# Kernel tuning notes

Measured on AMD Instinct MI355X. Metric: run time of the kernel, lower is better.

Reference implementation:

```python
"""Two layers of a hybrid decoder trunk with parallel head groups (Hymba-style).

Each layer applies a sandwich-normalised token-mixing sub-layer and then a sandwich-normalised
squared-ReLU MLP sub-layer. The token mixer splits its width between two head groups that read
the same RMS-normalised input through ONE combined input projection:
  * RWKV-7 time mixing (16 heads x 64): data-dependent decay, in-context learning rate,
    vector-valued delta-rule state update, value residual to layer 0, output gate.
  * MoBA block-sparse causal attention (8 heads x 128, rotary theta 1e4): 256-key blocks, each
    query keeps the top-3 fully-past blocks by q . mean(k_block) plus its own block (causal).
The two group outputs are concatenated and mapped by ONE output projection.

Inputs:  x (BATCH, SEQ, D_MODEL) float32 plus per-layer weights stacked on a leading DEPTH axis
         (value-residual weights on a leading DEPTH-1 axis, used by layers 1..DEPTH-1).
Output:  (BATCH, SEQ, D_MODEL).
"""
import jax, jax.numpy as jnp
from jax import lax

D_MODEL = 2048
BATCH = 2
SEQ = 4096
DEPTH = 2

MIX_WIDTH = D_MODEL
RWKV_WIDTH = MIX_WIDTH // 2
RWKV_HEAD = 64
RWKV_HEADS = RWKV_WIDTH // RWKV_HEAD
DECAY_LORA = 64
ICLR_LORA = 64
VRES_LORA = 32
GATE_LORA = 128
ATTN_WIDTH = MIX_WIDTH - RWKV_WIDTH
ATTN_HEAD = 128
ATTN_HEADS = ATTN_WIDTH // ATTN_HEAD
MOBA_BLOCK = 256
MOBA_TOPK = 3
QUERY_CHUNK = 16
ROPE_THETA = 10000.0
D_FF = 4 * D_MODEL
NORM_EPS = 1e-6
LNX_EPS = 64e-5
N_SHIFT = 3 * RWKV_WIDTH + DECAY_LORA + ICLR_LORA + GATE_LORA
N_IN = N_SHIFT + 3 * ATTN_WIDTH


def rms_norm(x, gain):
    xf = x.astype(jnp.float32)
    y = xf * lax.rsqrt(jnp.mean(xf * xf, axis=-1, keepdims=True) + NORM_EPS)
    return (y * gain.astype(jnp.float32)).astype(x.dtype)


def token_shift(z, mu):
    prev = jnp.pad(z[:, :-1], ((0, 0), (1, 0), (0, 0)))
    return z + (prev - z) * mu


def wkv7_scan(r, w, k, v, a, b):
    bsz, _, nh, n = r.shape

    def step(state, inp):
        r_t, w_t, k_t, v_t, a_t, b_t = inp
        sa = jnp.einsum('bhij,bhj->bhi', state, a_t)
        state = (state * w_t[:, :, None, :] + sa[..., None] * b_t[:, :, None, :]
                 + v_t[..., None] * k_t[:, :, None, :])
        return state, jnp.einsum('bhij,bhj->bhi', state, r_t)

    xs = tuple(jnp.moveaxis(t, 1, 0) for t in (r, w, k, v, a, b))
    state0 = jnp.zeros((bsz, nh, n, n), jnp.float32)
    _, y = lax.scan(step, state0, xs)
    return jnp.moveaxis(y, 0, 1)


def rwkv7_mix(zs, v_first, vres, w0, w2, a0, a2, g2, k_k, k_a, r_k, lnx_g, lnx_b):
    bsz, s, _ = zs.shape
    c = RWKV_WIDTH
    f32 = jnp.float32
    r, k, v = zs[..., :c], zs[..., c:2 * c], zs[..., 2 * c:3 * c]
    o = 3 * c
    wd = zs[..., o:o + DECAY_LORA]
    o += DECAY_LORA
    ad = zs[..., o:o + ICLR_LORA]
    o += ICLR_LORA
    gd = zs[..., o:o + GATE_LORA]
    w_log = -jax.nn.softplus(-(w0 + jnp.tanh(wd) @ w2)) - 0.5
    decay = jnp.exp(-jnp.exp(w_log.astype(f32)))
    a = jax.nn.sigmoid(a0 + ad @ a2)
    g = jax.nn.sigmoid(gd) @ g2
    if vres is not None:
        vd, v0, v2 = vres
        v = v + (v_first - v) * jax.nn.sigmoid(v0 + vd @ v2)
    heads = lambda t: t.reshape(bsz, s, RWKV_HEADS, RWKV_HEAD).astype(f32)
    kk = heads(k * k_k)
    kk = kk / jnp.maximum(jnp.sqrt(jnp.sum(kk * kk, axis=-1, keepdims=True)), 1e-12)
    k = k * (1 + (a - 1) * k_a)
    rh, kh, vh, ah = heads(r), heads(k), heads(v), heads(a)
    y = wkv7_scan(rh, heads(decay), kh, vh, -kk, kk * ah)
    mu = jnp.mean(y, axis=-1, keepdims=True)
    var = jnp.mean(jnp.square(y - mu), axis=-1, keepdims=True)
    yn = ((y - mu) * lax.rsqrt(var + LNX_EPS)).reshape(bsz, s, c)
    yn = yn * lnx_g.astype(f32) + lnx_b.astype(f32)
    bonus = jnp.sum(rh * kh * r_k.astype(f32), axis=-1, keepdims=True) * vh
    out = (yn + bonus.reshape(bsz, s, c)) * g.astype(f32)
    return out.astype(zs.dtype), v


def rope(x, positions):
    half = x.shape[-1] // 2
    inv_freq = ROPE_THETA ** (-jnp.arange(half, dtype=jnp.float32) / half)
    ang = positions.astype(jnp.float32)[:, None] * inv_freq[None, :]
    cos, sin = jnp.cos(ang), jnp.sin(ang)
    xf = x.astype(jnp.float32)
    x1, x2 = xf[..., :half], xf[..., half:]
    return jnp.concatenate([x1 * cos - x2 * sin, x2 * cos + x1 * sin], axis=-1).astype(x.dtype)


def moba_attention(q, k, v):
    bsz, nh, s, dh = q.shape
    f32 = jnp.float32
    nb = -(-s // MOBA_BLOCK)
    s_pad = nb * MOBA_BLOCK
    pad = ((0, 0), (0, 0), (0, s_pad - s), (0, 0))
    q, k, v = (jnp.pad(t, pad) for t in (q, k, v))
    k_blk = k.reshape(bsz, nh, nb, MOBA_BLOCK, dh).astype(f32)
    v_blk = v.reshape(bsz, nh, nb, MOBA_BLOCK, dh).astype(f32)
    k_mean = jnp.mean(k_blk, axis=3)
    gate = jnp.einsum('bhsd,bhnd->bhsn', q.astype(f32), k_mean)
    q_blk = jnp.arange(s_pad) // MOBA_BLOCK
    past = jnp.arange(nb)[None, :] < q_blk[:, None]
    gate = jnp.where(past, gate, -jnp.inf)
    topk = min(MOBA_TOPK, nb)
    sel_score, sel_idx = lax.top_k(gate, topk)
    sel_valid = jnp.isfinite(sel_score)

    n_chunks = s_pad // QUERY_CHUNK
    scale = dh ** -0.5

    def to_chunks(t):
        t = t.reshape(bsz, nh, n_chunks, QUERY_CHUNK, *t.shape[3:])
        return jnp.moveaxis(t, 2, 0)

    b_idx = jnp.arange(bsz)[:, None, None, None]
    h_idx = jnp.arange(nh)[None, :, None, None]
    q_offs = jnp.arange(QUERY_CHUNK)
    k_offs = jnp.arange(MOBA_BLOCK)

    def attend(inp):
        c, q_c, idx_c, valid_c = inp
        start = c * QUERY_CHUNK
        own = start // MOBA_BLOCK
        k_sel = k_blk[b_idx, h_idx, idx_c]
        v_sel = v_blk[b_idx, h_idx, idx_c]
        k_own = lax.dynamic_index_in_dim(k_blk, own, axis=2, keepdims=False)
        v_own = lax.dynamic_index_in_dim(v_blk, own, axis=2, keepdims=False)
        qf = q_c.astype(f32) * scale
        s_sel = jnp.einsum('bhqd,bhqkjd->bhqkj', qf, k_sel)
        s_sel = jnp.where(valid_c[..., None], s_sel, -jnp.inf)
        s_sel = s_sel.reshape(bsz, nh, QUERY_CHUNK, topk * MOBA_BLOCK)
        s_own = jnp.einsum('bhqd,bhjd->bhqj', qf, k_own)
        q_pos = start + q_offs
        k_pos = own * MOBA_BLOCK + k_offs
        s_own = jnp.where(k_pos[None, :] <= q_pos[:, None], s_own, -jnp.inf)
        p = jax.nn.softmax(jnp.concatenate([s_sel, s_own], axis=-1), axis=-1)
        p_sel = p[..., :topk * MOBA_BLOCK].reshape(bsz, nh, QUERY_CHUNK, topk, MOBA_BLOCK)
        p_own = p[..., topk * MOBA_BLOCK:]
        o = (jnp.einsum('bhqkj,bhqkjd->bhqd', p_sel, v_sel)
             + jnp.einsum('bhqj,bhjd->bhqd', p_own, v_own))
        return o.astype(q_c.dtype)

    out = lax.map(attend, (jnp.arange(n_chunks), to_chunks(q), to_chunks(sel_idx), to_chunks(sel_valid)))
    out = jnp.moveaxis(out, 0, 2).reshape(bsz, nh, s_pad, dh)
    return out[:, :, :s]


def setup_inputs(seed: int = 0) -> dict:
    key = jax.random.key(seed)
    ks = iter(jax.random.split(key, 32))
    nrm = lambda shape, scale: jax.random.normal(next(ks), shape, jnp.float32) * scale
    gain = lambda shape: 1.0 + nrm(shape, 0.05)
    unif = lambda shape: jax.random.uniform(next(ks), shape, jnp.float32)
    L, Lv, C = DEPTH, DEPTH - 1, RWKV_WIDTH
    return {
        'x': nrm((BATCH, SEQ, D_MODEL), 1.0),
        'norm_mix_pre': gain((L, D_MODEL)),
        'norm_mix_post': gain((L, D_MODEL)),
        'norm_mlp_pre': gain((L, D_MODEL)),
        'norm_mlp_post': gain((L, D_MODEL)),
        'w_in': nrm((L, D_MODEL, N_IN), D_MODEL ** -0.5),
        'w_in_vres': nrm((Lv, D_MODEL, VRES_LORA), D_MODEL ** -0.5),
        'shift_mu': unif((L, N_SHIFT)),
        'shift_mu_vres': unif((Lv, VRES_LORA)),
        'decay_w0': nrm((L, C), 0.5),
        'decay_w2': nrm((L, DECAY_LORA, C), 0.5 * DECAY_LORA ** -0.5),
        'iclr_a0': nrm((L, C), 0.5),
        'iclr_a2': nrm((L, ICLR_LORA, C), 0.5 * ICLR_LORA ** -0.5),
        'vres_v0': nrm((Lv, C), 0.5),
        'vres_v2': nrm((Lv, VRES_LORA, C), 0.5 * VRES_LORA ** -0.5),
        'gate_g2': nrm((L, GATE_LORA, C), GATE_LORA ** -0.5),
        'k_k': 0.85 + nrm((L, C), 0.05),
        'k_a': gain((L, C)),
        'r_k': nrm((L, RWKV_HEADS, RWKV_HEAD), 0.1),
        'lnx_gain': gain((L, C)),
        'lnx_bias': nrm((L, C), 0.01),
        'w_out': nrm((L, MIX_WIDTH, D_MODEL), MIX_WIDTH ** -0.5),
        'w_up': nrm((L, D_MODEL, D_FF), D_MODEL ** -0.5),
        'w_down': nrm((L, D_FF, D_MODEL), D_FF ** -0.5),
    }


def reference(x, norm_mix_pre, norm_mix_post, norm_mlp_pre, norm_mlp_post, w_in, w_in_vres,
              shift_mu, shift_mu_vres, decay_w0, decay_w2, iclr_a0, iclr_a2, vres_v0, vres_v2,
              gate_g2, k_k, k_a, r_k, lnx_gain, lnx_bias, w_out, w_up, w_down):
    bsz, s, _ = x.shape
    positions = jnp.arange(s)
    v_first = None
    for i in range(DEPTH):
        h = rms_norm(x, norm_mix_pre[i])
        w_comb = w_in[i] if i == 0 else jnp.concatenate([w_in[i], w_in_vres[i - 1]], axis=1)
        z = h @ w_comb
        z_rwkv = token_shift(z[..., :N_SHIFT], shift_mu[i])
        z_att = z[..., N_SHIFT:N_IN]
        vres = None if i == 0 else (token_shift(z[..., N_IN:], shift_mu_vres[i - 1]),
                                    vres_v0[i - 1], vres_v2[i - 1])
        y_r, v_r = rwkv7_mix(z_rwkv, v_first, vres, decay_w0[i], decay_w2[i], iclr_a0[i], iclr_a2[i],
                             gate_g2[i], k_k[i], k_a[i], r_k[i], lnx_gain[i], lnx_bias[i])
        if i == 0:
            v_first = v_r
        qkv = z_att.reshape(bsz, s, 3, ATTN_HEADS, ATTN_HEAD)
        q = rope(jnp.transpose(qkv[:, :, 0], (0, 2, 1, 3)), positions)
        k = rope(jnp.transpose(qkv[:, :, 1], (0, 2, 1, 3)), positions)
        v = jnp.transpose(qkv[:, :, 2], (0, 2, 1, 3))
        y_a = jnp.transpose(moba_attention(q, k, v), (0, 2, 1, 3)).reshape(bsz, s, ATTN_WIDTH)
        y = jnp.concatenate([y_r, y_a], axis=-1) @ w_out[i]
        x = x + rms_norm(y, norm_mix_post[i])
        h = rms_norm(x, norm_mlp_pre[i])
        m = jnp.square(jax.nn.relu(h @ w_up[i])) @ w_down[i]
        x = x + rms_norm(m, norm_mlp_post[i])
    return x
```

## Files before the change

kernel.hip:

```cpp
#include <hip/hip_runtime.h>
#include <cstdio>
#include <cstdint>
namespace pg8 {
#define PG8_LAS __attribute__((address_space(3)))
typedef unsigned short bf16_t;
typedef short bf16x8 __attribute__((ext_vector_type(8)));
typedef float f32x4 __attribute__((ext_vector_type(4)));
typedef unsigned u32x4 __attribute__((ext_vector_type(4)));
constexpr int BM = 256, BK = 64, HALF = 128, HTB = HALF * BK * 2  , STAGE_BYTES = 8 * HTB, NXCD = 8, WGM = 8;

__host__ __device__ __forceinline__ int lds_byte(int r, int c) { const int st = (r >> 4) * 2 + (c >> 5), rr = r & 15, cc = c & 31, ob = rr * 64 + cc * 2; return st * 1024 + (ob ^ (((ob >> 9) & 1) << 5)); }
__host__ __device__ __forceinline__ void stage_rc(int b, int& R, int& C) { const int st = b / 1024, sb = b % 1024, swz = sb ^ (((sb >> 9) & 1) << 5); R = (st >> 1) * 16 + swz / 64; C = (st & 1) * 32 + (swz % 64) / 2; }
__host__ __device__ __forceinline__ int perm32(int rho) { const int n = rho >> 4, i = rho & 15; return 8 * (i >> 2) + 4 * n + (i & 3); }

struct Unit { int pm, pn; };
struct Gemm { const bf16_t* A; const bf16_t* Bt; int M, N, K; };

struct StaticOrder {
    int nM, nN, nwg, G, c;
    __host__ __device__ void init(int M, int N, int G_, int c_) { nM = M / BM; nN = N / BM; nwg = nM * nN; G = G_; c = c_; }
    __host__ __device__ bool next(int i, Unit& u) const {
        const long L = (long)i * G + c; if (L >= nwg) return false;
        int wgid = (int)L; { const int q = nwg / NXCD, r = nwg % NXCD, xcd = wgid % NXCD, off = wgid / NXCD; wgid = (xcd < r ? xcd * (q + 1) : r * (q + 1) + (xcd - r) * q) + off; }
        const int nig = WGM * nN, gid = wgid / nig, fm = gid * WGM, gsz = (nM - fm) < WGM ? (nM - fm) : WGM;
// ... 214 lines not shown
#define XB_TMO      128
#define XB_XCNT(j)  (256  + 64 * (j))
#define XB_XSUB(j)  (1280 + 64 * (j))
#define XB_XGEN(j)  (2304 + 64 * (j))
#define XB_TOP      3328
#define XB_TOPGEN   3392
#define XCD_BAR_WORDS 3456
#define XB_SPIN_CAP (1u << 20)
__device__ __forceinline__ unsigned xb_ld(unsigned* p)              { return __hip_atomic_load(p, __ATOMIC_RELAXED, __HIP_MEMORY_SCOPE_AGENT); }
__device__ __forceinline__ unsigned xb_add(unsigned* p, unsigned v) { return __hip_atomic_fetch_add(p, v, __ATOMIC_RELAXED, __HIP_MEMORY_SCOPE_AGENT); }
__device__ __forceinline__ unsigned xb_xcc_id() { return (unsigned)__builtin_amdgcn_s_getreg((3 << 11) | 20) & 0xFu; }
#define XB_SPIN(cond, bar) do { unsigned _sp = 0; while (cond) { __builtin_amdgcn_s_sleep(1); \
    if ((++_sp & 255u) == 0u) { if (xb_ld(&(bar)[XB_TMO])) break; if (_sp > XB_SPIN_CAP) { atomicAdd(&(bar)[XB_TMO], 1u); break; } } } } while (0)
struct XcdBarrier { unsigned* bar; unsigned x; volatile LAS unsigned* st; };
__device__ __forceinline__ XcdBarrier xcd_barrier_post(unsigned* bar, volatile LAS unsigned* st) {
    XcdBarrier b; b.bar = bar; b.x = xb_xcc_id(); b.st = st;
    if (threadIdx.x == 0) (void)xb_add(&bar[XB_XCNT(b.x)], 1u);
    return b;
}
__device__ __forceinline__ void xcd_barrier_complete(unsigned* bar, unsigned x, unsigned& nloc, unsigned& nx) {
    const unsigned G = gridDim.x * gridDim.y * gridDim.z;
    unsigned sum, cnt, mine, sp = 0u;
    for (;;) {
        sum = 0u; cnt = 0u; mine = 0u;
#pragma unroll
        for (unsigned j = 0; j < 16; ++j) { const unsigned c = xb_ld(&bar[XB_XCNT(j)]); sum += c; cnt += (c > 0u) ? 1u : 0u; mine = (j == x) ? c : mine; }
        if (sum == G) break;
        __builtin_amdgcn_s_sleep(1);
        if ((++sp & 255u) == 0u) { if (xb_ld(&bar[XB_TMO])) break; if (sp > XB_SPIN_CAP) { atomicAdd(&bar[XB_TMO], 1u); break; } }
    }
    nloc = mine > 0u ? mine : 1u; nx = cnt > 0u ? cnt : 1u;
}
__device__ __forceinline__ void xcd_barrier(const XcdBarrier& b) {
    asm volatile("s_waitcnt vmcnt(0)" ::: "memory");
    __syncthreads();
    if (threadIdx.x == 0) {
        unsigned* bar = b.bar;
        __builtin_amdgcn_s_waitcnt(0);
        unsigned nloc = b.st[0], nx = b.st[1];
        if (nloc == 0u) { xcd_barrier_complete(bar, b.x, nloc, nx); b.st[0] = nloc; b.st[1] = nx; }
        const unsigned old = xb_add(&bar[XB_XSUB(b.x)], 1u);
        const unsigned gen = old / nloc;
        if (old + 1u == (gen + 1u) * nloc) {
            __builtin_amdgcn_fence(__ATOMIC_RELEASE, "agent");
            asm volatile("s_waitcnt vmcnt(0)" ::: "memory");
            const unsigned og = xb_add(&bar[XB_TOP], 1u);
            const unsigned tg = og / nx;
            if (og + 1u == (tg + 1u) * nx) xb_add(&bar[XB_TOPGEN], 1u);
            else XB_SPIN(xb_ld(&bar[XB_TOPGEN]) == tg, bar);
            __builtin_amdgcn_fence(__ATOMIC_ACQUIRE, "agent");
            xb_add(&bar[XB_XGEN(b.x)], 1u);
            asm volatile("s_waitcnt vmcnt(0)" ::: "memory");
        } else {
            XB_SPIN(xb_ld(&bar[XB_XGEN(b.x)]) == gen, bar);
            __builtin_amdgcn_fence(__ATOMIC_ACQUIRE, "agent");
            asm volatile("s_waitcnt vmcnt(0)" ::: "memory");
        }
    }
    __syncthreads();
}

struct Frame {
    LAS unsigned char* lds;
    volatile LAS unsigned* MISC;
    gu32* ctl;
    int tid, lane, wave, vcu, G, bx;
    float* out;
    unsigned char* ws;
};
enum { I_X = 0, I_NMIXPRE, I_NMIXPOST, I_NMLPPRE, I_NMLPPOST, I_WIN, I_WINV, I_MU, I_MUV, I_W0, I_W2, I_A0, I_A2, I_V0, I_V2, I_G2, I_KK, I_KA, I_RK, I_LNG, I_LNB, I_WOUT, I_WUP, I_WDN };

__device__ __forceinline__ const float* inp_(const Frame& F, int i) {
    const unsigned long long v = *(const LAS unsigned long long*)(F.lds + PTAB_OFF + 8 * i);
    const unsigned lo = __builtin_amdgcn_readfirstlane((unsigned)v), hi = __builtin_amdgcn_readfirstlane((unsigned)(v >> 32));
    return (const float*)(((unsigned long long)hi << 32) | lo);
}
#define INP(i) inp_(F, (i))
#define DPP_ADD(v, ctrl) ((v) + __builtin_bit_cast(float, __builtin_amdgcn_update_dpp(0, __builtin_bit_cast(int, (v)), (ctrl), 0xF, 0xF, true)))
__device__ __forceinline__ float wave_sum(float v) {
    v = DPP_ADD(v, 0xB1);
    v = DPP_ADD(v, 0x4E);
    v = DPP_ADD(v, 0x141);
    v = DPP_ADD(v, 0x140);
    v += __shfl_xor(v, 16); v += __shfl_xor(v, 32);
    return v;
}
__device__ __forceinline__ void transpose_item(const float* W, int K, int N, bf16* WT, int row_off, LAS float* scr, int item, int lane) {
    const int nblk = N / 32, kb = item / nblk, nb = item % nblk, k0 = 64 * kb, n0 = 32 * nb;
#pragma unroll 8
    for (int i = 0; i < 32; ++i) { const int kk = 2 * i + (lane >> 5); scr[kk * 33 + (lane & 31)] = W[(size_t)(k0 + kk) * N + n0 + (lane & 31)]; }
    LDS_WAIT(); asm volatile("" ::: "memory");
    const int c = lane & 7;
#pragma unroll
    for (int j = 0; j < 4; ++j) { const int n = (lane >> 3) + 8 * j; const LAS float* s = scr + (8 * c) * 33 + n;
        v4u o; o.x = pk2(s[0 * 33], s[1 * 33]); o.y = pk2(s[2 * 33], s[3 * 33]); o.z = pk2(s[4 * 33], s[5 * 33]); o.w = pk2(s[6 * 33], s[7 * 33]);
        *(GAS v4u*)(WT + (size_t)(row_off + n0 + n) * K + k0 + 8 * c) = o; }
    LDS_WAIT(); asm volatile("" ::: "memory");
}
__device__ __forceinline__ void rmsnorm_row_to_bf16(const float* xrow, const float* gain, bf16* orow, int lane) {
    const GAS f32x4* xr = (const GAS f32x4*)xrow + lane; const GAS f32x4* gr = (const GAS f32x4*)gain + lane;
    f32x4 v[8]; float s = 0.f;
#pragma unroll
    for (int j = 0; j < 8; ++j) { v[j] = xr[64 * j]; s += (v[j].x * v[j].x + v[j].y * v[j].y) + (v[j].z * v[j].z + v[j].w * v[j].w); }
    const float rs = 1.0f / sqrtf(wave_sum(s) * (1.f / D) + NORM_EPS);
    GAS v2u* o8 = (GAS v2u*)orow + lane;
#pragma unroll
    for (int j = 0; j < 8; ++j) { const f32x4 g = gr[64 * j]; v2u w; w.x = pk2(v[j].x * rs * g.x, v[j].y * rs * g.y); w.y = pk2(v[j].z * rs * g.z, v[j].w * rs * g.w); o8[64 * j] = w; }
}
__device__ __forceinline__ void ph_convert(Frame& F, int L) {
    LAS float* scr = (LAS float*)(F.lds + F.wave * 16384);
    const int gw = F.vcu * NWAVES + F.wave, NGW = F.G * NWAVES;
    bf16* WinT = (bf16*)(F.ws + WS_WIN); bf16* WoutT = (bf16*)(F.ws + WS_WOUT); bf16* WupT = (bf16*)(F.ws + WS_WUP); bf16* WdnT = (bf16*)(F.ws + WS_WDN);
    constexpr int I_IN = (D / 64) * (NIN / 32), I_VR = (D / 64), I_OUT = (D / 64) * (D / 32), I_UP = (D / 64) * (FF / 32), I_DN = (FF / 64) * (D / 32);
    const int nvr = (L > 0) ? I_VR : 0;
    const int NITEMS = I_IN + nvr + I_OUT + I_UP + I_DN;
    for (int it = gw; it < NITEMS; it += NGW) {
        int r = it;
        if (r < I_IN) { transpose_item(INP(I_WIN) + (size_t)L * D * NIN, D, NIN, WinT, 0, scr, r, F.lane); continue; } r -= I_IN;
        if (r < nvr) { transpose_item(INP(I_WINV) + (size_t)(L - 1) * D * 32, D, 32, WinT, NIN, scr, r, F.lane); continue; } r -= nvr;
        if (r < I_OUT) { transpose_item(INP(I_WOUT) + (size_t)L * D * D, D, D, WoutT, 0, scr, r, F.lane); continue; } r -= I_OUT;
        if (r < I_UP) { transpose_item(INP(I_WUP) + (size_t)L * D * FF, D, FF, WupT, 0, scr, r, F.lane); continue; } r -= I_UP;
        transpose_item(INP(I_WDN) + (size_t)L * FF * D, FF, D, WdnT, 0, scr, r, F.lane);
    }
    if (L > 0) {
        const int gt = F.vcu * NTHR + F.tid, NGT = F.G * NTHR;
        for (int i = gt; i < (NZ - NIN - 32) * (D / 8); i += NGT) *(GAS v4u*)(WinT + (size_t)(NIN + 32) * D + (size_t)i * 8) = (v4u){0u, 0u, 0u, 0u};
    }
    {
        bf16* W2T = (bf16*)(F.ws + WS_LW); bf16* A2T = W2T + C * 64; bf16* G2T = A2T + C * 64; bf16* V2T = G2T + C * 128;
        for (int it = gw; it < 32 + 32 + 64; it += NGW) {
            if (it < 32) transpose_item(INP(I_W2) + (size_t)L * 64 * C, 64, C, W2T, 0, scr, it, F.lane);
            else if (it < 64) transpose_item(INP(I_A2) + (size_t)L * 64 * C, 64, C, A2T, 0, scr, it - 32, F.lane);
            else transpose_item(INP(I_G2) + (size_t)L * 128 * C, 128, C, G2T, 0, scr, it - 64, F.lane);
        }
        const int gt = F.vcu * NTHR + F.tid, NGT = F.G * NTHR;
        if (L > 0) { const float* v2 = INP(I_V2) + (size_t)(L - 1) * 32 * C; for (int i = gt; i < 32 * C; i += NGT) { const int cch = i >> 5, k = i & 31; V2T[i] = (bf16)f2bf(v2[(size_t)k * C + cch]); } }
        if (L == 0) { float* RC = (float*)(F.ws + WS_ROPE); float* RS = RC + SEQ * 64;
            for (int i = gt; i < SEQ * 64; i += NGT) { const int pos = i >> 6, d = i & 63; const float inv_freq = exp2f(-(float)d * (13.287712379549449f / 64.0f)); float sn, cs; sincosf((float)pos * inv_freq, &sn, &cs); RC[i] = cs; RS[i] = sn; } }
    }
    if (L == 0) {
        bf16* HN = (bf16*)(F.ws + WS_HN);
        for (int m = gw; m < T; m += NGW) rmsnorm_row_to_bf16(INP(I_X) + (size_t)m * D, INP(I_NMIXPRE), HN + (size_t)m * D, F.lane);
    }
}
__device__ __forceinline__ void ph_resnorm(Frame& F, const float* y, const float* xin, const float* gA, const float* gB, float* xout, bf16* hn) {
    const int gw = F.vcu * NWAVES + F.wave, NGW = F.G * NWAVES;
    for (int m = gw; m < T; m += NGW) {
        const GAS f32x4* yr = (const GAS f32x4*)(y + (size_t)m * D) + F.lane; const GAS f32x4* xr = (const GAS f32x4*)(xin + (size_t)m * D) + F.lane;
        const GAS f32x4* ga = (const GAS f32x4*)gA + F.lane;
        f32x4 v[8]; float s = 0.f;
#pragma unroll
        for (int j = 0; j < 8; ++j) { v[j] = yr[64 * j]; s += (v[j].x * v[j].x + v[j].y * v[j].y) + (v[j].z * v[j].z + v[j].w * v[j].w); }
        const float rs = 1.0f / sqrtf(wave_sum(s) * (1.f / D) + NORM_EPS);
        float s2 = 0.f;
        GAS f32x4* xo = (GAS f32x4*)(xout + (size_t)m * D) + F.lane;
#pragma unroll
        for (int j = 0; j < 8; ++j) { const f32x4 g = ga[64 * j]; const f32x4 x = xr[64 * j];
            v[j].x = x.x + v[j].x * rs * g.x; v[j].y = x.y + v[j].y * rs * g.y; v[j].z = x.z + v[j].z * rs * g.z; v[j].w = x.w + v[j].w * rs * g.w;
            xo[64 * j] = v[j]; s2 += (v[j].x * v[j].x + v[j].y * v[j].y) + (v[j].z * v[j].z + v[j].w * v[j].w); }
        if (gB) {
            const float rs2 = 1.0f / sqrtf(wave_sum(s2) * (1.f / D) + NORM_EPS);
            const GAS f32x4* gb = (const GAS f32x4*)gB + F.lane; GAS v2u* o8 = (GAS v2u*)(hn + (size_t)m * D) + F.lane;
#pragma unroll
            for (int j = 0; j < 8; ++j) { const f32x4 g = gb[64 * j]; v2u w; w.x = pk2(v[j].x * rs2 * g.x, v[j].y * rs2 * g.y); w.y = pk2(v[j].z * rs2 * g.z, v[j].w * rs2 * g.w); o8[64 * j] = w; }
        }
    }
}
__device__ __forceinline__ float sigmoidf_(float x) { return 1.0f / (1.0f + __expf(-x)); }
// ... 253 lines not shown
            acc = mfma32(*(const LAS bf16x8*)Asrc, *(const LAS bf16x8*)Bsrc, acc);
            acc = mfma32(*(const LAS bf16x8*)(Asrc + 64), *(const LAS bf16x8*)(Bsrc + 64), acc);
            *(LAS v2u*)(lds + L_W2T + (16 * nt + fr) * CP + (16 * mt + 4 * g) * 2) = pk4(acc);
        }
    }
    __syncthreads();
    {
        const LAS unsigned char* rhs = lds + (w < 4 ? L_AT : L_W2T) + (16 * (w & 3) + fr) * CP;
        LAS unsigned char* xout = lds + (w < 4 ? L_PT : L_QT) + (16 * (w & 3) + fr) * CP;
        bf16x4 X[4];
#pragma unroll
        for (int bq = 0; bq < 4; ++bq) {
            const v2u rv = *(const LAS v2u*)(rhs + (16 * bq + 4 * g) * 2);
            f32x4 y = (f32x4){bflo(rv.x), bfhi(rv.x), bflo(rv.y), bfhi(rv.y)};
#pragma unroll
            for (int kb = 0; kb < bq; ++kb) {
                const bf16x4 nf = *(const LAS bf16x4*)(lds + L_AAB + (16 * bq + fr) * CP + (16 * kb + 4 * g) * 2);
                y = mfma16(nf, X[kb], y);
            }
            const v2u yb = pk4(y);
            const bf16x4 tf = *(const LAS bf16x4*)(lds + L_TB + bq * 512 + fr * 32 + g * 8);
            const f32x4 xr = mfma16(tf, __builtin_bit_cast(bf16x4, yb), (f32x4){0.f, 0.f, 0.f, 0.f});
            const v2u xb = pk4(xr);
            X[bq] = __builtin_bit_cast(bf16x4, xb);
            *(LAS v2u*)(xout + (16 * bq + 4 * g) * 2) = xb;
        }
    }
    __syncthreads();
    {
        const int nt = w & 3;
        const LAS float* GL = (const LAS float*)(lds + L_GL);
        if (w < 4) {
            const LAS unsigned char* Bb = lds + L_BT + (16 * nt + fr) * CP + g * 16;
            const bf16x8 bb0 = *(const LAS bf16x8*)Bb, bb1 = *(const LAS bf16x8*)(Bb + 64);
            const LAS unsigned char* Bq = lds + L_QT + (16 * nt + fr) * CP + g * 16;
            const bf16x8 bq0 = *(const LAS bf16x8*)Bq, bq1 = *(const LAS bf16x8*)(Bq + 64);
            const LAS unsigned char* Bv = lds + L_VT + (16 * nt + fr) * CP + g * 16;
            const bf16x8 bv0 = *(const LAS bf16x8*)Bv, bv1 = *(const LAS bf16x8*)(Bv + 64);
            const int jn = 16 * nt + fr; const float glj = GL[jn];
            bf16* Mg = (bf16*)(F.ws + WS_CM) + (size_t)unit * 4096;
            float* Gg = (float*)(F.ws + WS_CG) + (size_t)unit * 4096;
#pragma unroll
            for (int mt = 0; mt < 4; ++mt) {
                const LAS unsigned char* Ap = lds + L_PT + (16 * mt + fr) * CP + g * 16;
                f32x4 acc = (f32x4){0.f, 0.f, 0.f, 0.f};
                acc = mfma32(*(const LAS bf16x8*)Ap, bb0, acc); acc = mfma32(*(const LAS bf16x8*)(Ap + 64), bb1, acc);
#pragma unroll
                for (int i = 0; i < 4; ++i) acc[i] = glj * (acc[i] + ((16 * mt + 4 * g + i == jn) ? 1.f : 0.f));
                *(GAS v2u*)(Mg + jn * 64 + 16 * mt + 4 * g) = pk4(acc);
                const LAS unsigned char* Ab = lds + L_BT + (16 * mt + fr) * CP + g * 16;
                const LAS unsigned char* Ak = lds + L_KT + (16 * mt + fr) * CP + g * 16;
                f32x4 ga = (f32x4){0.f, 0.f, 0.f, 0.f};
                ga = mfma32(*(const LAS bf16x8*)Ab, bq0, ga); ga = mfma32(*(const LAS bf16x8*)(Ab + 64), bq1, ga);
                ga = mfma32(*(const LAS bf16x8*)Ak, bv0, ga); ga = mfma32(*(const LAS bf16x8*)(Ak + 64), bv1, ga);
                const f32x4 gl4 = *(const LAS f32x4*)(GL + 16 * mt + 4 * g);
                ga = ga * gl4;
                *(GAS f32x4*)(Gg + ((nt * 4 + mt) * 64 + lane) * 4) = ga;
            }
        } else {
            const LAS unsigned char* Bb = lds + L_ARB + (16 * nt + fr) * CP + g * 16;
            const bf16x8 bb0 = *(const LAS bf16x8*)Bb, bb1 = *(const LAS bf16x8*)(Bb + 64);
            const LAS unsigned char* Bk = lds + L_ARK + (16 * nt + fr) * CP + g * 16;
            const bf16x8 bk0 = *(const LAS bf16x8*)Bk, bk1 = *(const LAS bf16x8*)(Bk + 64);
            const int tn = 16 * nt + fr;
            bf16* Ryg = (bf16*)(F.ws + WS_CRY) + (size_t)unit * 4096;
            float* Ycg = (float*)(F.ws + WS_CYC) + (size_t)unit * 4096;
#pragma unroll
            for (int mt = 0; mt < 4; ++mt) {
                const LAS unsigned char* Ap = lds + L_PT + (16 * mt + fr) * CP + g * 16;
                const v2u rv = *(const LAS v2u*)(lds + L_ARR + tn * CP + (16 * mt + 4 * g) * 2);
                f32x4 acc = (f32x4){bflo(rv.x), bfhi(rv.x), bflo(rv.y), bfhi(rv.y)};
                acc = mfma32(*(const LAS bf16x8*)Ap, bb0, acc); acc = mfma32(*(const LAS bf16x8*)(Ap + 64), bb1, acc);
                *(GAS v2u*)(Ryg + tn * 64 + 16 * mt + 4 * g) = pk4(acc);
                const LAS unsigned char* Aq = lds + L_QT + (16 * mt + fr) * CP + g * 16;
                const LAS unsigned char* Av = lds + L_VT + (16 * mt + fr) * CP + g * 16;
                f32x4 ya = (f32x4){0.f, 0.f, 0.f, 0.f};
                ya = mfma32(*(const LAS bf16x8*)Aq, bb0, ya); ya = mfma32(*(const LAS bf16x8*)(Aq + 64), bb1, ya);
                ya = mfma32(*(const LAS bf16x8*)Av, bk0, ya); ya = mfma32(*(const LAS bf16x8*)(Av + 64), bk1, ya);
                *(GAS f32x4*)(Ycg + ((mt * 4 + nt) * 64 + lane) * 4) = ya;
            }
        }
    }
}
__device__ __forceinline__ void wkv_r2_wave(Frame& F, int bh, int nt) {
    const int lane = F.lane, fr = lane & 15, g = lane >> 4;
    const bf16* Mg = (const bf16*)(F.ws + WS_CM) + (size_t)bh * NCHK * 4096;
    const float* Gg = (const float*)(F.ws + WS_CG) + (size_t)bh * NCHK * 4096;
    bf16* Sg = (bf16*)(F.ws + WS_CS) + (size_t)bh * NCHK * 4096;
    f32x4 S[4];
#pragma unroll
    for (int mt = 0; mt < 4; ++mt) S[mt] = (f32x4){0.f, 0.f, 0.f, 0.f};
    v2u mA[4][2][2]; f32x4 gC[4];
#define R2_LOAD(cidx) do { const bf16* Mc_ = Mg + (size_t)(cidx) * 4096; const float* Gc_ = Gg + (size_t)(cidx) * 4096; \
        _Pragma("unroll") for (int mt = 0; mt < 4; ++mt) { gC[mt] = *(const GAS f32x4*)(Gc_ + ((nt * 4 + mt) * 64 + lane) * 4); \
            _Pragma("unroll") for (int ks = 0; ks < 2; ++ks) { const bf16* mp = Mc_ + (16 * mt + fr) * 64 + 32 * ks + 4 * g; mA[mt][ks][0] = *(const GAS v2u*)mp; mA[mt][ks][1] = *(const GAS v2u*)(mp + 16); } } } while (0)
    R2_LOAD(0);
    for (int c = 0; c < NCHK; ++c) {
        v2u sb[4];
#pragma unroll
        for (int mt = 0; mt < 4; ++mt) { sb[mt] = pk4(S[mt]); *(GAS v2u*)(Sg + (size_t)c * 4096 + (16 * nt + fr) * 64 + 16 * mt + 4 * g) = sb[mt]; }
        const bf16x8 bf0 = __builtin_bit_cast(bf16x8, (v4u){sb[0].x, sb[0].y, sb[1].x, sb[1].y});
        const bf16x8 bf1 = __builtin_bit_cast(bf16x8, (v4u){sb[2].x, sb[2].y, sb[3].x, sb[3].y});
        f32x4 Sn[4];
#pragma unroll
        for (int mt = 0; mt < 4; ++mt) {
            const bf16x8 a0 = __builtin_bit_cast(bf16x8, (v4u){mA[mt][0][0].x, mA[mt][0][0].y, mA[mt][0][1].x, mA[mt][0][1].y});
            const bf16x8 a1 = __builtin_bit_cast(bf16x8, (v4u){mA[mt][1][0].x, mA[mt][1][0].y, mA[mt][1][1].x, mA[mt][1][1].y});
            Sn[mt] = mfma32(a0, bf0, gC[mt]); Sn[mt] = mfma32(a1, bf1, Sn[mt]);
        }
        if (c + 1 < NCHK) R2_LOAD(c + 1);
#pragma unroll
        for (int mt = 0; mt < 4; ++mt) S[mt] = Sn[mt];
    }
#undef R2_LOAD
}
__device__ __forceinline__ void wkv_r3_wave(Frame& F, int L, int unit) {
    const int c = unit % NCHK, bh = unit / NCHK, h = bh % NH, b = bh / NH;
    const int lane = F.lane, fr = lane & 15, g = lane >> 4;
    const bf16* Sg = (const bf16*)(F.ws + WS_CS) + (size_t)unit * 4096;
    const bf16* Ryg = (const bf16*)(F.ws + WS_CRY) + (size_t)unit * 4096;
    const float* Ycg = (const float*)(F.ws + WS_CYC) + (size_t)unit * 4096;
    const bf16* SV = (const bf16*)(F.ws + WS_SV); const bf16* SG = (const bf16*)(F.ws + WS_SG); const float* BON = (const float*)(F.ws + WS_BON);
    bf16* YC = (bf16*)(F.ws + WS_YC);
    const float* lg = INP(I_LNG) + (size_t)L * C + h * HD; const float* lb = INP(I_LNB) + (size_t)L * C + h * HD;
    const size_t tok0 = (size_t)b * SEQ + (size_t)c * 64;
    bf16x8 sa[4][2];
#pragma unroll
    for (int mt = 0; mt < 4; ++mt)
#pragma unroll
        for (int ks = 0; ks < 2; ++ks) sa[mt][ks] = *(const GAS bf16x8*)(Sg + (16 * mt + fr) * 64 + 32 * ks + 8 * g);
    f32x4 lgv[4], lbv[4];
#pragma unroll
    for (int mt = 0; mt < 4; ++mt) { lgv[mt] = *(const GAS f32x4*)(lg + 16 * mt + 4 * g); lbv[mt] = *(const GAS f32x4*)(lb + 16 * mt + 4 * g); }
#pragma unroll
    for (int nt = 0; nt < 4; ++nt) {
        const int t = 16 * nt + fr;
        const bf16x8 rb0 = *(const GAS bf16x8*)(Ryg + t * 64 + 8 * g), rb1 = *(const GAS bf16x8*)(Ryg + t * 64 + 32 + 8 * g);
        f32x4 y[4]; float s = 0.f;
#pragma unroll
        for (int mt = 0; mt < 4; ++mt) {
            f32x4 acc = *(const GAS f32x4*)(Ycg + ((mt * 4 + nt) * 64 + lane) * 4);
            acc = mfma32(sa[mt][0], rb0, acc); acc = mfma32(sa[mt][1], rb1, acc);
            y[mt] = acc; s += (acc[0] + acc[1]) + (acc[2] + acc[3]);
        }
        s += __shfl_xor(s, 16); s += __shfl_xor(s, 32);
        const float mean = s * (1.f / HD); float q = 0.f;
#pragma unroll
        for (int mt = 0; mt < 4; ++mt) { y[mt] = y[mt] - mean; q += (y[mt][0] * y[mt][0] + y[mt][1] * y[mt][1]) + (y[mt][2] * y[mt][2] + y[mt][3] * y[mt][3]); }
        q += __shfl_xor(q, 16); q += __shfl_xor(q, 32);
        const float rstd = 1.0f / sqrtf(q * (1.f / HD) + LNX_EPS);
        const float bon = BON[(tok0 + t) * NH + h];
#pragma unroll
        for (int mt = 0; mt < 4; ++mt) {
            const size_t o = (tok0 + t) * C + h * HD + 16 * mt + 4 * g;
            const v2u vv = *(const GAS v2u*)(SV + o), gg = *(const GAS v2u*)(SG + o);
            f32x4 r;
            r[0] = (y[mt][0] * rstd * lgv[mt][0] + lbv[mt][0] + bon * bflo(vv.x)) * bflo(gg.x);
            r[1] = (y[mt][1] * rstd * lgv[mt][1] + lbv[mt][1] + bon * bfhi(vv.x)) * bfhi(gg.x);
            r[2] = (y[mt][2] * rstd * lgv[mt][2] + lbv[mt][2] + bon * bflo(vv.y)) * bflo(gg.y);
            r[3] = (y[mt][3] * rstd * lgv[mt][3] + lbv[mt][3] + bon * bfhi(vv.y)) * bfhi(gg.y);
            *(GAS v2u*)(YC + (tok0 + t) * D + h * HD + 16 * mt + 4 * g) = pk4(r);
        }
    }
}

__device__ __forceinline__ int crow(int r, int hi) { return (r & 3) + 8 * (r >> 2) + 4 * hi; }
typedef short s16x4 __attribute__((ext_vector_type(4)));
typedef float f32x2_t __attribute__((ext_vector_type(2))); typedef __bf16 bf16x2_t __attribute__((ext_vector_type(2)));
__device__ __forceinline__ unsigned cvtpk(float lo, float hi) { f32x2_t v = {lo, hi}; bf16x2_t b = __builtin_convertvector(v, bf16x2_t); return __builtin_bit_cast(unsigned, b); }
__device__ __forceinline__ s16x4 vtr(const LAS unsigned char* p) { return __builtin_bit_cast(s16x4, __builtin_amdgcn_ds_read_tr16_b64_v4i16((LAS s16x4*)p)); }
constexpr float ATT_THR = 6.0f;
constexpr int A_KB = 0, A_VB = 65536, A_KM = 131072;
__device__ __forceinline__ void attn2_unit(Frame& F, int b, int h, int qb, int half) {
    const bf16* AQ = (const bf16*)(F.ws + WS_AQ); const bf16* AKp = (const bf16*)(F.ws + WS_AK); const bf16* Z = (const bf16*)(F.ws + WS_Z); const float* KM = (const float*)(F.ws + WS_KM);
    bf16* YC = (bf16*)(F.ws + WS_YC);
    const int tid = F.tid, lane = F.lane, w = F.wave, qg = w & 3, kvh = w >> 2, r32 = lane & 31, hi = lane >> 5;
    LAS unsigned char* lds = F.lds;
    const size_t tb = (size_t)b * SEQ; const int q0w = qb * MB + 128 * half + 32 * qg;
    __syncthreads();
    for (int i = tid; i < NBLK * AD; i += NTHR) { const float v = KM[(size_t)(b * AH + h) * NBLK * AD + i]; const unsigned hb = f2bf(v); const float rem = v - __builtin_bit_cast(float, hb << 16);
        ((LAS unsigned short*)(lds + A_KM))[i] = (unsigned short)hb; ((LAS unsigned short*)(lds + A_KM + 4096))[i] = (unsigned short)f2bf(rem); }
    bf16x8 qr[8];
    { const bf16* Qp = AQ + (tb + q0w + r32) * C + h * AD + hi * 8;
#pragma unroll
      for (int d0 = 0; d0 < 8; ++d0) qr[d0] = *(const GAS bf16x8*)(Qp + d0 * 16); }
    const int n_own = half ? 2 : 1, NS = n_own + 2 * qb;
    const bf16* Kg = AKp + tb * C + h * AD; const bf16* Vg = Z + tb * NZ + ZV + h * AD;
#define STEP_KB(si) (((si) < n_own) ? (qb * MB + 128 * (si)) : ((((si) - n_own) >> 1) * MB + 128 * (((si) - n_own) & 1)))
    const int dl_r = lane >> 4, dl_cs = lane & 15;
#define ATT_LOAD(si, bi) do { const int kb_ = STEP_KB(si); _Pragma("unroll") for (int i_ = 0; i_ < 4; ++i_) { const int pi_ = w + 8 * i_; const int row_ = 4 * pi_ + dl_r; \
        __builtin_amdgcn_global_load_lds((const GAS unsigned*)(Kg + (size_t)(kb_ + row_) * C + ((dl_cs ^ (row_ & 15)) << 3)), (LAS unsigned*)(lds + A_KB + (bi) * 32768 + pi_ * 1024), 16, 0, 0); \
        __builtin_amdgcn_global_load_lds((const GAS unsigned*)(Vg + (size_t)(kb_ + row_) * NZ + ((dl_cs ^ ((row_ & 3) << 2)) << 3)), (LAS unsigned*)(lds + A_VB + (bi) * 32768 + pi_ * 1024), 16, 0, 0); } } while (0)
    ATT_LOAD(0, 0);
    __syncthreads();
    unsigned selmask;
    {
        f32x16 ga = (f32x16){0.f};
// ... 52 lines not shown
#pragma unroll
                    for (int r = 0; r < 16; ++r) { const int kpos = kt + 32 * kb2 + crow(r, hi); p[kb2][r] = (kpos <= qpos) ? p[kb2][r] : -1e30f; }
            }
            const bool ok = own || ((selmask >> ((si - n_own) >> 1)) & 1u);
            float mx = fmaxf(p[0][0], p[1][0]);
#pragma unroll
            for (int r = 1; r < 16; ++r) mx = fmaxf(mx, fmaxf(p[0][r], p[1][r]));
            mx = fmaxf(mx, __shfl_xor(mx, 32));
            mx = ok ? mx : -1e30f;
            if (__any(mx > m_run + ATT_THR)) {
                const float m_new = fmaxf(m_run, mx); const float alpha = __builtin_amdgcn_exp2f(m_run - m_new);
                m_run = m_new; l_run *= alpha;
#pragma unroll
                for (int dt = 0; dt < 4; ++dt)
#pragma unroll
                    for (int r = 0; r < 16; ++r) O[dt][r] *= alpha;
            }
            float ls = 0.f;
#pragma unroll
            for (int kb2 = 0; kb2 < 2; ++kb2)
#pragma unroll
                for (int r = 0; r < 16; ++r) { const float e = __builtin_amdgcn_exp2f(p[kb2][r] - m_run); p[kb2][r] = e; ls += e; }
            l_run += ok ? ls : 0.f;
            const unsigned okm = ok ? 0xffffffffu : 0u;
#pragma unroll
            for (int kb2 = 0; kb2 < 2; ++kb2)
#pragma unroll
                for (int s = 0; s < 2; ++s) {
                    v4u pw; pw.x = cvtpk(p[kb2][8 * s + 0], p[kb2][8 * s + 1]) & okm; pw.y = cvtpk(p[kb2][8 * s + 2], p[kb2][8 * s + 3]) & okm;
                    pw.z = cvtpk(p[kb2][8 * s + 4], p[kb2][8 * s + 5]) & okm; pw.w = cvtpk(p[kb2][8 * s + 6], p[kb2][8 * s + 7]) & okm;
                    const bf16x8 pf = __builtin_bit_cast(bf16x8, pw);
                    const int key0 = 32 * kb2 + 16 * s + 4 * hi + trq;
#pragma unroll
                    for (int dt = 0; dt < 4; ++dt) {
                        const int dby = (32 * dt + 16 * trg + 4 * trp) * 2;
                        const s16x4 lo = vtr(vb_ + key0 * 256 + (dby ^ ((key0 & 3) << 6)));
                        const s16x4 hi4 = vtr(vb_ + (key0 + 8) * 256 + (dby ^ (((key0 + 8) & 3) << 6)));
                        const bf16x8 vf = (bf16x8){lo[0], lo[1], lo[2], lo[3], hi4[0], hi4[1], hi4[2], hi4[3]};
                        O[dt] = __builtin_amdgcn_mfma_f32_32x32x16_bf16(vf, pf, O[dt], 0, 0, 0);
                    }
                }
        }
        VM_WAIT();
        __syncthreads();
    }
    LAS float* cb = (LAS float*)lds + (size_t)qg * 64 * 67;
    if (kvh == 1) {
        LAS float* cp = cb + lane * 67;
        cp[64] = m_run; cp[65] = l_run;
#pragma unroll
        for (int dt = 0; dt < 4; ++dt)
#pragma unroll
            for (int r = 0; r < 16; ++r) cp[dt * 16 + r] = O[dt][r];
    }
    __syncthreads();
    if (kvh == 0) {
        const LAS float* cp = cb + lane * 67;
        const float m1 = cp[64], l1 = cp[65];
        const float m = fmaxf(m_run, m1); const float a0 = __builtin_amdgcn_exp2f(m_run - m), a1 = __builtin_amdgcn_exp2f(m1 - m);
        float l = l_run * a0 + l1 * a1; l += __shfl_xor(l, 32);
        const float inv = 1.0f / l;
#pragma unroll
        for (int dt = 0; dt < 4; ++dt)
#pragma unroll
            for (int r = 0; r < 16; ++r) O[dt][r] = (O[dt][r] * a0 + cp[dt * 16 + r] * a1) * inv;
    }
    __syncthreads();
    if (kvh == 0) {
        LAS unsigned char* st = lds + 69632 + qg * (32 * 272);
#pragma unroll
        for (int dt = 0; dt < 4; ++dt)
#pragma unroll
            for (int rq = 0; rq < 4; ++rq) { v2u wv; wv.x = cvtpk(O[dt][4 * rq], O[dt][4 * rq + 1]); wv.y = cvtpk(O[dt][4 * rq + 2], O[dt][4 * rq + 3]);
                *(LAS v2u*)(st + r32 * 272 + (32 * dt + 8 * rq + 4 * hi) * 2) = wv; }
        LDS_WAIT(); asm volatile("" ::: "memory");
#pragma unroll
        for (int i = 0; i < 8; ++i) { const int row = i * 4 + (lane >> 4), ch = lane & 15;
            const v4u v = *(const LAS v4u*)(st + row * 272 + ch * 16);
            *(GAS v4u*)(YC + (tb + q0w + row) * D + C + h * AD + ch * 8) = v; }
    }
#undef STEP_KB
#undef ATT_LOAD
}
__device__ __forceinline__ void ph_wkv_r1(Frame& F, int L) { for (int u = F.vcu; u < NUNIT; u += F.G) wkv_r1_unit(F, L, u); }
__device__ __forceinline__ void ph_wkv_r2(Frame& F) { if (F.wave == 0) for (int id = F.vcu; id < BATCH * NH * 4; id += F.G) wkv_r2_wave(F, id >> 2, id & 3); }
__device__ __forceinline__ void ph_mixer(Frame& F, int L) {
    for (int u = F.vcu * NWAVES + F.wave; u < NUNIT; u += F.G * NWAVES) wkv_r3_wave(F, L, u);
    for (int it = F.vcu; it < BATCH * AH * NBLK; it += F.G) { const int bh = it >> 4, rem = it & 15, qlo = rem >> 1, hf = rem & 1;
        for (int k = 0; k < 2; ++k) attn2_unit(F, bh / AH, bh % AH, k ? qlo : NBLK - 1 - qlo, k ? hf : 1 - hf); }
}

constexpr int PH_PER_LAYER = 11, NPHASE = DEPTH * PH_PER_LAYER;
#ifndef MK_N_LAUNCHES
#define MK_N_LAUNCHES 1
#endif
struct Args { const float* in[24]; float* out; unsigned char* ws; int ph_lo, ph_hi, li, pad; };
__global__ void __launch_bounds__(NTHR, 2) mega_fwd(Args args) {
    extern __shared__ __attribute__((aligned(16))) unsigned char lds[];
    Frame F;
    F.lds = (LAS unsigned char*)lds;
    F.MISC = (volatile LAS unsigned*)(F.lds + MISC_OFF);
    F.tid = threadIdx.x; F.lane = F.tid & 63; F.wave = __builtin_amdgcn_readfirstlane(F.tid >> 6);
    F.G = gridDim.x; { const int bx = blockIdx.x; F.vcu = (F.G % 8 == 0) ? (bx % 8) * (F.G / 8) + bx / 8 : bx; }
    F.ws = args.ws; F.out = args.out; F.ctl = (gu32*)(args.ws + WS_CTL);
    for (int u = F.tid; u < (LDS_BYTES - LDSCTL_OFF) / 4; u += NTHR) ((LAS unsigned*)(F.lds + LDSCTL_OFF))[u] = 0u;
    __syncthreads();
    if (F.tid < 24) *(LAS unsigned long long*)(F.lds + PTAB_OFF + 8 * F.tid) = (unsigned long long)args.in[F.tid];
    __syncthreads();
    XcdBarrier bar; bar.bar = (unsigned*)(F.ctl + CW_BAR) + args.li * XCD_BAR_WORDS; bar.x = 0; bar.st = nullptr;
    const bool one_launch = (args.ph_hi - args.ph_lo) > 1;
    if (one_launch) bar = xcd_barrier_post((unsigned*)(F.ctl + CW_BAR) + args.li * XCD_BAR_WORDS, F.MISC + 8);
    bf16* HN = (bf16*)(F.ws + WS_HN); bf16* YC = (bf16*)(F.ws + WS_YC); bf16* Zb = (bf16*)(F.ws + WS_Z); bf16* U = (bf16*)(F.ws + WS_U);
    float* Y2 = (float*)(F.ws + WS_Y2); float* Mo = (float*)(F.ws + WS_M);
#ifdef PROBE_DUP_MASK
    bool dup_done = false;
#endif
    for (int ph = args.ph_lo; ph < args.ph_hi; ++ph) {
        const int L = ph / PH_PER_LAYER, p = ph % PH_PER_LAYER;
        { int t_ = threadIdx.x; asm volatile("" : "+v"(t_)); F.tid = t_; F.lane = t_ & 63; F.wave = __builtin_amdgcn_readfirstlane(t_ >> 6); }
        { unsigned long long w_ = (unsigned long long)args.ws, o_ = (unsigned long long)args.out; asm volatile("" : "+s"(w_), "+s"(o_)); F.ws = (unsigned char*)w_; F.out = (float*)o_; F.ctl = (gu32*)w_; }
        { int g_ = gridDim.x, b_ = blockIdx.x; asm volatile("" : "+s"(g_), "+s"(b_)); F.G = g_; F.bx = b_; F.vcu = (g_ % 8 == 0) ? (b_ % 8) * (g_ / 8) + b_ / 8 : b_; }
        { unsigned l_ = (unsigned)(unsigned long long)(LAS unsigned char*)lds; asm volatile("" : "+s"(l_)); F.lds = (LAS unsigned char*)(unsigned long long)l_; }
        switch (p) {
        case 0: ph_convert(F, L); break;
        case 1: { pg8::Gemm g{HN, (const bf16*)(F.ws + WS_WIN), T, (L == 0) ? NIN : NZ, D}; pg8::StaticOrder S; S.init(T, (L == 0) ? NIN : NZ, F.G, F.bx);
                  pg8::EpiBf16<0> E{Zb, NZ}; pg8::gemm_phase<pg8::EpiBf16<0>, pg8::StaticOrder, true, true>(F.lds, g, S, E, F.tid); } break;
        case 2: ph_prep(F, L); break;
        case 3: ph_wkv_r1(F, L); break;
        case 4: ph_wkv_r2(F); break;
        case 5: ph_mixer(F, L); break;
        case 6: { pg8::Gemm g{YC, (const bf16*)(F.ws + WS_WOUT), T, D, D}; pg8::StaticOrder S; S.init(T, D, F.G, F.bx);
                  pg8::EpiF32 E{Y2, D}; pg8::gemm_phase<pg8::EpiF32, pg8::StaticOrder, true, true>(F.lds, g, S, E, F.tid); } break;
        case 7: ph_resnorm(F, Y2, (L == 0) ? INP(I_X) : F.out, INP(I_NMIXPOST) + (size_t)L * D, INP(I_NMLPPRE) + (size_t)L * D, F.out, HN); break;
        case 8: { pg8::Gemm g{HN, (const bf16*)(F.ws + WS_WUP), T, FF, D}; pg8::StaticOrder S; S.init(T, FF, F.G, F.bx);
                  pg8::EpiBf16<2> E{U, FF}; pg8::gemm_phase<pg8::EpiBf16<2>, pg8::StaticOrder, true, true>(F.lds, g, S, E, F.tid); } break;
        case 9: { pg8::Gemm g{U, (const bf16*)(F.ws + WS_WDN), T, D, FF}; pg8::StaticOrder S; S.init(T, D, F.G, F.bx);
                  pg8::EpiF32 E{Mo, D}; pg8::gemm_phase<pg8::EpiF32, pg8::StaticOrder, true, true>(F.lds, g, S, E, F.tid); } break;
        case 10: ph_resnorm(F, Mo, F.out, INP(I_NMLPPOST) + (size_t)L * D, (L + 1 < DEPTH) ? INP(I_NMIXPRE) + (size_t)(L + 1) * D : nullptr, F.out, HN); break;
        }
        if (ph + 1 < args.ph_hi) xcd_barrier(bar);
#ifdef PROBE_DUP_MASK
        if (((PROBE_DUP_MASK >> p) & 1) && !dup_done) { dup_done = true; --ph; } else dup_done = false;
#endif
    }
}

extern "C" void kernel_launch(void* const* d_in, const int* in_sizes, int n_in, void* d_out, int out_size, void* d_ws, size_t ws_size, hipStream_t stream) {
    static int grid = 0;
    if (grid == 0) {
        if (n_in != 24 || in_sizes[0] != T * D || out_size != T * D || ws_size < WS_END) { fprintf(stderr, "kernel_launch: unexpected shapes (n_in %d, in0 %d, out %d, ws %zu)\n", n_in, n_in > 0 ? in_sizes[0] : -1, out_size, ws_size); grid = -1; return; }
        int dev = 0, cus = 0, per_cu = 0;
        if (hipGetDevice(&dev) != hipSuccess || hipDeviceGetAttribute(&cus, hipDeviceAttributeMultiprocessorCount, dev) != hipSuccess) { grid = -1; return; }
        if (hipFuncSetAttribute((const void*)mega_fwd, hipFuncAttributeMaxDynamicSharedMemorySize, LDS_BYTES) != hipSuccess) { fprintf(stderr, "kernel_launch: hipFuncSetAttribute failed\n"); grid = -1; return; }
        if (hipOccupancyMaxActiveBlocksPerMultiprocessor(&per_cu, (const void*)mega_fwd, NTHR, LDS_BYTES) != hipSuccess || per_cu < 1) { fprintf(stderr, "kernel_launch: occupancy query says %d\n", per_cu); per_cu = 1; }
        (void)hipGetLastError();
        grid = cus * (per_cu > 1 ? 1 : per_cu);
    }
    if (grid < 0) return;
    (void)hipMemsetAsync((char*)d_ws + WS_CTL, 0, CTL_ZERO_BYTES, stream);
    Args a{};
    for (int i = 0; i < 24; ++i) a.in[i] = (const float*)d_in[i];
    a.out = (float*)d_out; a.ws = (unsigned char*)d_ws;
    const int nl = MK_N_LAUNCHES;
    for (int li = 0; li < nl; ++li) {
        a.li = li; a.ph_lo = (int)((long)NPHASE * li / nl); a.ph_hi = (int)((long)NPHASE * (li + 1) / nl);
        if (a.ph_hi - a.ph_lo > 1) {
            void* kargs[] = {&a};
            hipError_t e = hipLaunchCooperativeKernel((const void*)mega_fwd, dim3(grid), dim3(NTHR), kargs, LDS_BYTES, stream);
// ... 7 lines not shown
```

Baseline: 2.892 ms.

## Stage WKV chunk-state recurrence through LDS with whole-block cooperative prefetch

The sequential chunk-state recurrence (phase r2) is reorganised so each block handles a whole head. All threads cooperatively prefetch the transition matrices and carry terms several chunks ahead into double-buffered LDS, and four waves each run one 16-column slice of the MFMA update. Previously a single wave per block loaded everything directly from global memory one chunk ahead. The wave reduction now finishes with readlane instead of two shuffles, and r1 units are assigned in contiguous ranges per block. The cost is a block-wide barrier per chunk, and fewer blocks do r2 work (one per head instead of four waves per head).

```diff
diff --git a/kernel.hip b/kernel.hip
--- a/kernel.hip
+++ b/kernel.hip
@@ -320,8 +320,9 @@
     v = DPP_ADD(v, 0x4E);
     v = DPP_ADD(v, 0x141);
     v = DPP_ADD(v, 0x140);
-    v += __shfl_xor(v, 16); v += __shfl_xor(v, 32);
-    return v;
+    const float r0 = __builtin_bit_cast(float, __builtin_amdgcn_readlane(__builtin_bit_cast(int, v), 0)), r1 = __builtin_bit_cast(float, __builtin_amdgcn_readlane(__builtin_bit_cast(int, v), 16));
+    const float r2 = __builtin_bit_cast(float, __builtin_amdgcn_readlane(__builtin_bit_cast(int, v), 32)), r3 = __builtin_bit_cast(float, __builtin_amdgcn_readlane(__builtin_bit_cast(int, v), 48));
+    return (r0 + r1) + (r2 + r3);
 }
 __device__ __forceinline__ void transpose_item(const float* W, int K, int N, bf16* WT, int row_off, LAS float* scr, int item, int lane) {
     const int nblk = N / 32, kb = item / nblk, nb = item % nblk, k0 = 64 * kb, n0 = 32 * nb;
@@ -741,37 +742,44 @@
         }
     }
 }
-__device__ __forceinline__ void wkv_r2_wave(Frame& F, int bh, int nt) {
-    const int lane = F.lane, fr = lane & 15, g = lane >> 4;
+constexpr int R2_SLOT = 9216 + 16384;
+__device__ __forceinline__ void wkv_r2_head(Frame& F, int bh) {
+    const int tid = F.tid, lane = F.lane, w = F.wave, fr = lane & 15, g = lane >> 4, nt = w;
+    LAS unsigned char* lds = F.lds;
     const bf16* Mg = (const bf16*)(F.ws + WS_CM) + (size_t)bh * NCHK * 4096;
     const float* Gg = (const float*)(F.ws + WS_CG) + (size_t)bh * NCHK * 4096;
     bf16* Sg = (bf16*)(F.ws + WS_CS) + (size_t)bh * NCHK * 4096;
     f32x4 S[4];
 #pragma unroll
     for (int mt = 0; mt < 4; ++mt) S[mt] = (f32x4){0.f, 0.f, 0.f, 0.f};
-    v2u mA[4][2][2]; f32x4 gC[4];
-#define R2_LOAD(cidx) do { const bf16* Mc_ = Mg + (size_t)(cidx) * 4096; const float* Gc_ = Gg + (size_t)(cidx) * 4096; \
-        _Pragma("unroll") for (int mt = 0; mt < 4; ++mt) { gC[mt] = *(const GAS f32x4*)(Gc_ + ((nt * 4 + mt) * 64 + lane) * 4); \
-            _Pragma("unroll") for (int ks = 0; ks < 2; ++ks) { const bf16* mp = Mc_ + (16 * mt + fr) * 64 + 32 * ks + 4 * g; mA[mt][ks][0] = *(const GAS v2u*)mp; mA[mt][ks][1] = *(const GAS v2u*)(mp + 16); } } } while (0)
-    R2_LOAD(0);
-    for (int c = 0; c < NCHK; ++c) {
-        v2u sb[4];
-#pragma unroll
-        for (int mt = 0; mt < 4; ++mt) { sb[mt] = pk4(S[mt]); *(GAS v2u*)(Sg + (size_t)c * 4096 + (16 * nt + fr) * 64 + 16 * mt + 4 * g) = sb[mt]; }
-        const bf16x8 bf0 = __builtin_bit_cast(bf16x8, (v4u){sb[0].x, sb[0].y, sb[1].x, sb[1].y});
-        const bf16x8 bf1 = __builtin_bit_cast(bf16x8, (v4u){sb[2].x, sb[2].y, sb[3].x, sb[3].y});
-        f32x4 Sn[4];
-#pragma unroll
-        for (int mt = 0; mt < 4; ++mt) {
-            const bf16x8 a0 = __builtin_bit_cast(bf16x8, (v4u){mA[mt][0][0].x, mA[mt][0][0].y, mA[mt][0][1].x, mA[mt][0][1].y});
-            const bf16x8 a1 = __builtin_bit_cast(bf16x8, (v4u){mA[mt][1][0].x, mA[mt][1][0].y, mA[mt][1][1].x, mA[mt][1][1].y});
-            Sn[mt] = mfma32(a0, bf0, gC[mt]); Sn[mt] = mfma32(a1, bf1, Sn[mt]);
-        }
-        if (c + 1 < NCHK) R2_LOAD(c + 1);
-#pragma unroll
-        for (int mt = 0; mt < 4; ++mt) S[mt] = Sn[mt];
-    }
-#undef R2_LOAD
+    v4u rm[4], rg0[4], rg1[4];
+#define R2_GLOAD(k, cidx) do { if ((cidx) < NCHK) { rm[k] = *(const GAS v4u*)(Mg + (size_t)(cidx) * 4096 + tid * 8); \
+        rg0[k] = *(const GAS v4u*)(Gg + (size_t)(cidx) * 4096 + tid * 4); rg1[k] = *(const GAS v4u*)(Gg + (size_t)(cidx) * 4096 + (tid + NTHR) * 4); } } while (0)
+#define R2_LSTORE(k, slot) do { LAS unsigned char* sp_ = lds + (slot) * R2_SLOT; *(LAS v4u*)(sp_ + (tid >> 3) * CP + (tid & 7) * 16) = rm[k]; \
+        *(LAS v4u*)(sp_ + 9216 + tid * 16) = rg0[k]; *(LAS v4u*)(sp_ + 9216 + (tid + NTHR) * 16) = rg1[k]; } while (0)
+    __syncthreads();
+    R2_GLOAD(0, 0); R2_LSTORE(0, 0);
+    R2_GLOAD(0, 1); R2_GLOAD(1, 2); R2_GLOAD(2, 3); R2_GLOAD(3, 4);
+    __syncthreads();
+#define R2_STEP(k, c) do { \
+        R2_LSTORE(k, ((c) + 1) & 1); R2_GLOAD(k, (c) + 5); \
+        if (w < 4) { const LAS unsigned char* sp_ = lds + ((c) & 1) * R2_SLOT; \
+            v2u sb[4]; \
+            _Pragma("unroll") for (int mt = 0; mt < 4; ++mt) { sb[mt] = pk4(S[mt]); *(GAS v2u*)(Sg + (size_t)(c) * 4096 + (16 * nt + fr) * 64 + 16 * mt + 4 * g) = sb[mt]; } \
+            const bf16x8 bf0 = __builtin_bit_cast(bf16x8, (v4u){sb[0].x, sb[0].y, sb[1].x, sb[1].y}); \
+            const bf16x8 bf1 = __builtin_bit_cast(bf16x8, (v4u){sb[2].x, sb[2].y, sb[3].x, sb[3].y}); \
+            _Pragma("unroll") for (int mt = 0; mt < 4; ++mt) { \
+                const LAS unsigned char* mp = sp_ + (16 * mt + fr) * CP + g * 8; \
+                const v2u a00 = *(const LAS v2u*)mp, a01 = *(const LAS v2u*)(mp + 32), a10 = *(const LAS v2u*)(mp + 64), a11 = *(const LAS v2u*)(mp + 96); \
+                f32x4 acc = *(const LAS f32x4*)(sp_ + 9216 + ((nt * 4 + mt) * 64 + lane) * 16); \
+                acc = mfma32(__builtin_bit_cast(bf16x8, (v4u){a00.x, a00.y, a01.x, a01.y}), bf0, acc); \
+                acc = mfma32(__builtin_bit_cast(bf16x8, (v4u){a10.x, a10.y, a11.x, a11.y}), bf1, acc); \
+                S[mt] = acc; } } \
+        __syncthreads(); } while (0)
+    for (int c = 0; c < NCHK; c += 4) { R2_STEP(0, c); R2_STEP(1, c + 1); R2_STEP(2, c + 2); R2_STEP(3, c + 3); }
+#undef R2_GLOAD
+#undef R2_LSTORE
+#undef R2_STEP
 }
 __device__ __forceinline__ void wkv_r3_wave(Frame& F, int L, int unit) {
     const int c = unit % NCHK, bh = unit / NCHK, h = bh % NH, b = bh / NH;
@@ -990,8 +998,8 @@
 #undef STEP_KB
 #undef ATT_LOAD
 }
-__device__ __forceinline__ void ph_wkv_r1(Frame& F, int L) { for (int u = F.vcu; u < NUNIT; u += F.G) wkv_r1_unit(F, L, u); }
-__device__ __forceinline__ void ph_wkv_r2(Frame& F) { if (F.wave == 0) for (int id = F.vcu; id < BATCH * NH * 4; id += F.G) wkv_r2_wave(F, id >> 2, id & 3); }
+__device__ __forceinline__ void ph_wkv_r1(Frame& F, int L) { const int upc = (NUNIT + F.G - 1) / F.G; for (int k = 0; k < upc; ++k) { const int u = F.vcu * upc + k; if (u < NUNIT) wkv_r1_unit(F, L, u); } }
+__device__ __forceinline__ void ph_wkv_r2(Frame& F) { for (int bh = F.vcu; bh < BATCH * NH; bh += F.G) wkv_r2_head(F, bh); }
 __device__ __forceinline__ void ph_mixer(Frame& F, int L) {
     for (int u = F.vcu * NWAVES + F.wave; u < NUNIT; u += F.G * NWAVES) wkv_r3_wave(F, L, u);
     for (int it = F.vcu; it < BATCH * AH * NBLK; it += F.G) { const int bh = it >> 4, rem = it & 15, qlo = rem >> 1, hf = rem & 1;
```

After: 2.860 ms. About the same (-1.1%).
